# Performance work log

Hardware: AMD Instinct MI355X
Metric: run time of the kernel (lower is better)

Reference implementation:

```python
"""Hybrid streaming-encoder residual block (one layer, DEPTH = 1).

Layer structure (sandwich RMSNorm around every sub-layer):
  x <- x + 1/2 * post1( SwiGLU_1( pre1(x) ) )             macaron half-step FFN
  h  = preM(x)
  [qA fA iA gA | qB kB vB | gateA gateB] = h @ W_in       single combined input projection
  yA = HGRN2 gated linear recurrence (16 heads, 128x128 state per head)
  yB = chunked band attention (16 heads, own chunk + 8 previous chunks, rel-pos bias)
  m  = sigmoid(gateA + bA) * (yA @ W_upA) + sigmoid(gateB + bB) * (yB @ W_upB)
  x <- x + postM( m @ W_out )
  x <- x + 1/2 * post2( SwiGLU_2( pre2(x) ) )             macaron half-step FFN

Input  x: (BATCH, SEQ, D_MODEL) float32.
Output  : (BATCH, SEQ, D_MODEL).
All token mixing is chunk-causal with CHUNK = 64 frames (the recurrence is frame-causal).
"""
import jax, jax.numpy as jnp
from jax import lax
import numpy as np

D_MODEL = 4096
BATCH = 2
SEQ = 8192
DEPTH = 1

CHUNK = 64
D_FF = ((8 * D_MODEL // 3 + 127) // 128) * 128
MACARON_WEIGHT = 0.5
NORM_EPS = 1e-6

D_HGRN = D_MODEL // 2
HGRN_EXPAND = 128
HGRN_HEADS = D_HGRN // HGRN_EXPAND
HGRN_DK = HGRN_EXPAND
HGRN_DV = D_HGRN // HGRN_HEADS

D_ATTN = D_MODEL // 2
ATTN_HEADS = 16
ATTN_HEAD_DIM = D_ATTN // ATTN_HEADS
LEFT_CHUNKS = 8
BAND = (LEFT_CHUNKS + 1) * CHUNK
MAX_REL = 256

IN_SIZES = (D_HGRN, D_HGRN, D_HGRN, D_HGRN, D_ATTN, D_ATTN, D_ATTN, D_MODEL, D_MODEL)
IN_COLS = int(sum(IN_SIZES))
IN_SPLITS = tuple(int(s) for s in np.cumsum(IN_SIZES)[:-1])


def rmsnorm(x, g):
    xf = x.astype(jnp.float32)
    y = xf * lax.rsqrt(jnp.mean(xf * xf, axis=-1, keepdims=True) + NORM_EPS)
    return (y * g.astype(jnp.float32)).astype(x.dtype)


def swiglu_half_step(x, pre_g, post_g, w1, w3, w2):
    h = rmsnorm(x, pre_g)
    y = (jax.nn.silu(h @ w1) * (h @ w3)) @ w2
    return x + MACARON_WEIGHT * rmsnorm(y, post_g)


def hgrn2_mixer(q_raw, f_raw, i_raw, g_raw, lb, norm_g):
    """HGRN2: S_t = diag(f_t) S_{t-1} + (1 - f_t) i_t^T ; o_t = S_t^T q_t, chunkwise form.
    q_raw, f_raw: (B, S, H*DK); i_raw, g_raw: (B, S, H*DV); lb: (H*DK,) lower bound."""
    B, S, _ = q_raw.shape
    nc = S // CHUNK
    dtype = q_raw.dtype

    def to_chunks(t, d):
        return t.reshape(B, nc, CHUNK, HGRN_HEADS, d).transpose(1, 0, 3, 2, 4).astype(jnp.float32)

    f = lb + (1.0 - lb) * jax.nn.sigmoid(f_raw.astype(jnp.float32))
    q = to_chunks(jax.nn.silu(q_raw.astype(jnp.float32)), HGRN_DK)
    k = to_chunks(1.0 - f, HGRN_DK)
    logf = to_chunks(jnp.log(f), HGRN_DK)
    v = to_chunks(i_raw, HGRN_DV)
    tri = jnp.tril(jnp.ones((CHUNK, CHUNK), dtype=bool))[:, :, None]

    def step(state, xs):
        qc, kc, vc, lfc = xs
        a = jnp.cumsum(lfc, axis=2)
        diff = a[:, :, :, None, :] - a[:, :, None, :, :]
        decay = jnp.exp(jnp.where(tri, diff, -jnp.inf))
        scores = jnp.einsum('bhtsk,bhsk->bhts', decay * qc[:, :, :, None, :], kc)
        o = jnp.einsum('bhts,bhsv->bhtv', scores, vc)
        o = o + jnp.einsum('bhtk,bhkv->bhtv', qc * jnp.exp(a), state)
        a_last = a[:, :, -1:, :]
        new_state = jnp.exp(a_last[:, :, 0, :])[..., None] * state + jnp.einsum(
            'bhsk,bhsv->bhkv', kc * jnp.exp(a_last - a), vc)
        return new_state, o

    s0 = jnp.zeros((B, HGRN_HEADS, HGRN_DK, HGRN_DV), jnp.float32)
    _, o = lax.scan(step, s0, (q, k, v, logf))
    o = o.transpose(1, 0, 3, 2, 4).reshape(B, S, HGRN_HEADS, HGRN_DV)
    o = o * lax.rsqrt(jnp.mean(o * o, axis=-1, keepdims=True) + NORM_EPS)
    o = o * norm_g.astype(jnp.float32).reshape(HGRN_HEADS, HGRN_DV)
    o = o.reshape(B, S, D_HGRN) * jax.nn.silu(g_raw.astype(jnp.float32))
    return o.astype(dtype)


def chunk_band_attention(q_raw, k_raw, v_raw, rel_bias):
    """Each chunk attends to its own chunk and the previous LEFT_CHUNKS chunks.
    q_raw, k_raw, v_raw: (B, S, H*Dh); rel_bias: (H, 2*MAX_REL+1)."""
    B, S, _ = q_raw.shape
    nc = S // CHUNK
    pad = LEFT_CHUNKS * CHUNK

    def heads(t):
        return t.reshape(B, S, ATTN_HEADS, ATTN_HEAD_DIM).transpose(0, 2, 1, 3)

    q = heads(q_raw) * (ATTN_HEAD_DIM ** -0.5)
    k = jnp.pad(heads(k_raw), ((0, 0), (0, 0), (pad, 0), (0, 0)))
    v = jnp.pad(heads(v_raw), ((0, 0), (0, 0), (pad, 0), (0, 0)))
    q_chunks = q.reshape(B, ATTN_HEADS, nc, CHUNK, ATTN_HEAD_DIM).transpose(2, 0, 1, 3, 4)

    qi = jnp.arange(CHUNK)[:, None]
    kj = jnp.arange(BAND)[None, :]
    rel = qi - kj + pad
    bias = rel_bias.astype(jnp.float32)[:, jnp.clip(rel, -MAX_REL, MAX_REL) + MAX_REL]

    def one_chunk(args):
        c, q_blk = args
        start = c * CHUNK
        k_band = lax.dynamic_slice_in_dim(k, start, BAND, axis=2)
        v_band = lax.dynamic_slice_in_dim(v, start, BAND, axis=2)
        s = jnp.einsum('bhqd,bhkd->bhqk', q_blk, k_band).astype(jnp.float32) + bias
        s = jnp.where(kj >= pad - start, s, -jnp.inf)
        p = jax.nn.softmax(s, axis=-1).astype(v_band.dtype)
        return jnp.einsum('bhqk,bhkd->bhqd', p, v_band)

    out = lax.map(one_chunk, (jnp.arange(nc, dtype=jnp.int32), q_chunks))
    return out.transpose(1, 0, 3, 2, 4).reshape(B, S, D_ATTN)


def setup_inputs(seed: int = 0) -> dict:
    key = jax.random.key(seed)
    ks = jax.random.split(key, 20)
    f32 = jnp.float32

    def w(k, shape, fan_in):
        return jax.random.normal(k, shape, f32) * (fan_in ** -0.5)

    def gain(k, shape):
        return 1.0 + 0.1 * jax.random.normal(k, shape, f32)

    return {
        "x": jax.random.normal(ks[0], (BATCH, SEQ, D_MODEL), f32),
        "ffn1_pre_g": gain(ks[1], (DEPTH, D_MODEL)),
        "ffn1_post_g": gain(ks[2], (DEPTH, D_MODEL)),
        "ffn1_w1": w(ks[3], (DEPTH, D_MODEL, D_FF), D_MODEL),
        "ffn1_w3": w(ks[4], (DEPTH, D_MODEL, D_FF), D_MODEL),
        "ffn1_w2": w(ks[5], (DEPTH, D_FF, D_MODEL), D_FF),
        "mix_pre_g": gain(ks[6], (DEPTH, D_MODEL)),
        "mix_post_g": gain(ks[7], (DEPTH, D_MODEL)),
        "w_in": w(ks[8], (DEPTH, D_MODEL, IN_COLS), D_MODEL),
        "b_gate": 0.1 * jax.random.normal(ks[9], (DEPTH, 2, D_MODEL), f32),
        "hgrn_lb_logits": 0.5 * jax.random.normal(ks[10], (DEPTH + 1, D_HGRN), f32),
        "hgrn_norm_g": gain(ks[11], (DEPTH, D_HGRN)),
        "rel_bias": 0.2 * jax.random.normal(ks[12], (DEPTH, ATTN_HEADS, 2 * MAX_REL + 1), f32),
        "w_up_a": w(ks[13], (DEPTH, D_HGRN, D_MODEL), D_HGRN),
        "w_up_b": w(ks[14], (DEPTH, D_ATTN, D_MODEL), D_ATTN),
        "w_out": w(ks[15], (DEPTH, D_MODEL, D_MODEL), D_MODEL),
        "ffn2_pre_g": gain(ks[16], (DEPTH, D_MODEL)),
        "ffn2_post_g": gain(ks[17], (DEPTH, D_MODEL)),
        "ffn2_w1": w(ks[18], (DEPTH, D_MODEL, D_FF), D_MODEL),
        "ffn2_w3": w(ks[19], (DEPTH, D_MODEL, D_FF), D_MODEL),
        "ffn2_w2": w(jax.random.fold_in(key, 99), (DEPTH, D_FF, D_MODEL), D_FF),
    }


def reference(x, ffn1_pre_g, ffn1_post_g, ffn1_w1, ffn1_w3, ffn1_w2,
              mix_pre_g, mix_post_g, w_in, b_gate, hgrn_lb_logits, hgrn_norm_g,
              rel_bias, w_up_a, w_up_b, w_out,
              ffn2_pre_g, ffn2_post_g, ffn2_w1, ffn2_w3, ffn2_w2):
    lower_bounds = jnp.cumsum(jax.nn.softmax(hgrn_lb_logits.astype(jnp.float32), axis=0), axis=0)
    for layer in range(DEPTH):
        x = swiglu_half_step(x, ffn1_pre_g[layer], ffn1_post_g[layer],
                             ffn1_w1[layer], ffn1_w3[layer], ffn1_w2[layer])
        h = rmsnorm(x, mix_pre_g[layer])
        proj = h @ w_in[layer]
        qa, fa, ia, ga, qb, kb, vb, gate_a, gate_b = jnp.split(proj, IN_SPLITS, axis=-1)
        y_a = hgrn2_mixer(qa, fa, ia, ga, lower_bounds[layer], hgrn_norm_g[layer]) @ w_up_a[layer]
        y_b = chunk_band_attention(qb, kb, vb, rel_bias[layer]) @ w_up_b[layer]
        g_a = jax.nn.sigmoid(gate_a + b_gate[layer, 0])
        g_b = jax.nn.sigmoid(gate_b + b_gate[layer, 1])
        y = (g_a * y_a + g_b * y_b) @ w_out[layer]
        x = x + rmsnorm(y, mix_post_g[layer])
        x = swiglu_half_step(x, ffn2_pre_g[layer], ffn2_post_g[layer],
                             ffn2_w1[layer], ffn2_w3[layer], ffn2_w2[layer])
    return x
```

## Files before the change

### kernel.hip

```cpp
#include <hip/hip_runtime.h>
#include <cstdio>
#include <cstdint>
__device__ __forceinline__ int lane_now() { unsigned m = ~0u; asm volatile("" : "+s"(m)); return (int)__builtin_amdgcn_mbcnt_hi(m, __builtin_amdgcn_mbcnt_lo(m, 0u)); }
__device__ __forceinline__ void wht8(float (&v)[8]) {
#pragma unroll
    for (int h = 1; h < 8; h <<= 1)
#pragma unroll
        for (int i = 0; i < 8; i += 2 * h)
#pragma unroll
            for (int j = i; j < i + h; ++j) { const float a = v[j], b = v[j + h]; v[j] = a + b; v[j + h] = a - b; }
}
__device__ __forceinline__ void wht_x(float (&v)[8], int mask, int lane) {
    const float sg = (lane & mask) ? -1.0f : 1.0f;
#pragma unroll
    for (int i = 0; i < 8; ++i) { const float p = __shfl_xor(v[i], mask); v[i] = __builtin_fmaf(v[i], sg, p); }
}
template <int CTRL>
__device__ __forceinline__ float dpp_f(float x) { return __builtin_bit_cast(float, __builtin_amdgcn_update_dpp(0, __builtin_bit_cast(int, x), CTRL, 0xF, 0xF, true)); }
template <int CTRL>
__device__ __forceinline__ void wht_q(float (&v)[8], int mask, int lane) {
    const float sg = (lane & mask) ? -1.0f : 1.0f;
#pragma unroll
    for (int i = 0; i < 8; ++i) { const float p = dpp_f<CTRL>(v[i]); v[i] = __builtin_fmaf(v[i], sg, p); }
}
constexpr int NQ8S = 1;
__host__ __device__ constexpr int q8_seg(int s) { return NQ8S == 1 ? 1 : (s == 0 ? 1 : s == 1 ? 2 : 6); }
__host__ __device__ constexpr int bf_seg(int s) { return NQ8S == 1 ? (s == 0 ? 0 : s + 1) : (s == 0 ? 0 : s == 1 ? 3 : s == 2 ? 4 : 5); }
constexpr bool DQ1 = true, DQ2 = true;
constexpr int TAILNB = 80;
constexpr bool TAILW2 = DQ2;
namespace pg8 {
#define PG8_LAS __attribute__((address_space(3)))
typedef unsigned short bf16_t;
typedef short bf16x8 __attribute__((ext_vector_type(8)));
typedef float f32x4 __attribute__((ext_vector_type(4)));
typedef unsigned u32x4 __attribute__((ext_vector_type(4)));
typedef unsigned u32x2 __attribute__((ext_vector_type(2)));
constexpr int BM = 256, BK = 64, HALF = 128, HTB = HALF * BK * 2  , STAGE_BYTES = 8 * HTB, NXCD = 8, WGM = 4;

__host__ __device__ __forceinline__ int lds_byte(int r, int c) { const int st = (r >> 4) * 2 + (c >> 5), rr = r & 15, cc = c & 31, ob = rr * 64 + cc * 2; return st * 1024 + (ob ^ (((ob >> 9) & 1) << 5)); }
__host__ __device__ __forceinline__ void stage_rc(int b, int& R, int& C) { const int st = b / 1024, sb = b % 1024, swz = sb ^ (((sb >> 9) & 1) << 5); R = (st >> 1) * 16 + swz / 64; C = (st & 1) * 32 + (swz % 64) / 2; }
__host__ __device__ __forceinline__ int perm32(int rho) { const int n = rho >> 4, i = rho & 15; return 8 * (i >> 2) + 4 * n + (i & 3); }

struct Unit { int pm, pn; };
struct Gemm { const bf16_t* A; const bf16_t* Bt; int M, N, K; };

struct StaticOrder {
    int nM, nN, nwg, G, c, wv;
    __host__ __device__ void init(int M, int N, int G_, int c_) { nM = M / BM; nN = N / BM; nwg = nM * nN; G = G_; c = c_; }
    __host__ __device__ bool next(int i, Unit& u) const {
        const long L = (long)i * G + c; if (L >= nwg) return false;
        int wgid = (int)L; { const int q = nwg / NXCD, r = nwg % NXCD, xcd = wgid % NXCD, off = wgid / NXCD; wgid = (xcd < r ? xcd * (q + 1) : r * (q + 1) + (xcd - r) * q) + off; }
        const int nig = WGM * nN, gid = wgid / nig, fm = gid * WGM, gsz = (nM - fm) < WGM ? (nM - fm) : WGM;
        u.pm = fm + ((wgid % nig) % gsz); u.pn = (wgid % nig) / gsz; return true;
    }
    __device__ __forceinline__ void a_ready(const Unit&) const {}
    __device__ __forceinline__ void done(const Unit&) const {}
};

typedef float f32x2c_t __attribute__((ext_vector_type(2))); typedef __bf16 bf16x2c_t __attribute__((ext_vector_type(2)));
__device__ __forceinline__ unsigned cvt_pk_bf16(float lo, float hi) { f32x2c_t v = {lo, hi}; bf16x2c_t b = __builtin_convertvector(v, bf16x2c_t); return __builtin_bit_cast(unsigned, b); }
typedef unsigned u32x2_t __attribute__((ext_vector_type(2)));
__device__ __forceinline__ unsigned pk4_g8(float a, float b, float c, float d) {
// ... 132 lines not shown
#pragma unroll
            for (int n = 0; n < 2; ++n) cs[bj][n] = *(const f32x4*)(CM + brow + bj * HALF + 4 * n) * (1.0f / 127.0f);
        float sav[2][4];
#pragma unroll
        for (int ai = 0; ai < 2; ++ai)
#pragma unroll
            for (int m = 0; m < 4; ++m) sav[ai][m] = SA[row0 + ai * HALF + m * 16];
#pragma unroll
        for (int ai = 0; ai < 2; ++ai)
#pragma unroll
            for (int m = 0; m < 4; ++m) { const int row = row0 + ai * HALF + m * 16; const float sa = sav[ai][m]; bf16_t* rowp = O + (size_t)row * ldc + col0;
                float v[8];
#pragma unroll
                for (int j = 0; j < 4; ++j) { v[j] = siluf(i2f(acc[ai][0][m][0][j]) * sa * cs[0][0][j]) * (i2f(acc[ai][1][m][0][j]) * sa * cs[1][0][j]);
                                              v[4 + j] = siluf(i2f(acc[ai][0][m][1][j]) * sa * cs[0][1][j]) * (i2f(acc[ai][1][m][1][j]) * sa * cs[1][1][j]); }
                if constexpr (HAD) {
                    const int ln = fr + 16 * fq;
                    wht8(v); wht_x(v, 16, ln); wht_x(v, 32, ln);
                }
                u32x4 w; w.x = cvt_pk_bf16(v[0], v[1]); w.y = cvt_pk_bf16(v[2], v[3]); w.z = cvt_pk_bf16(v[4], v[5]); w.w = cvt_pk_bf16(v[6], v[7]);
                *(u32x4*)rowp = w; }
    }
};
struct EpiBf16Q8 {
    static constexpr bool PERM = true, AFTER_DRAIN = false; static constexpr int MID_T = -1;
    bf16_t* O; int ldc; const float* SA; const float* CM; float mul;
    __device__ __forceinline__ void operator()(const f32x4 (&acc)[2][2][4][2], const Unit& u, int wr, int wc, int fr, int fq) const {
        int row0 = u.pm * BM + wr * 64 + fr, col0 = u.pn * BM + wc * 32 + 8 * fq;
        asm volatile("" : "+v"(row0), "+v"(col0));
        f32x4 cs[2][2];
#pragma unroll
        for (int bj = 0; bj < 2; ++bj)
#pragma unroll
            for (int n = 0; n < 2; ++n) cs[bj][n] = *(const f32x4*)(CM + col0 + bj * HALF + 4 * n) * (mul / 127.0f);
#pragma unroll
        for (int ai = 0; ai < 2; ++ai)
#pragma unroll
            for (int m = 0; m < 4; ++m) { const int row = row0 + ai * HALF + m * 16; const float sa = SA[row]; bf16_t* rowp = O + (size_t)row * ldc + col0;
#pragma unroll
                for (int bj = 0; bj < 2; ++bj) { f32x4 v0, v1;
#pragma unroll
                    for (int j = 0; j < 4; ++j) { v0[j] = i2f(acc[ai][bj][m][0][j]) * sa * cs[bj][0][j]; v1[j] = i2f(acc[ai][bj][m][1][j]) * sa * cs[bj][1][j]; }
                    u32x4 w; w.x = cvt_pk_bf16(v0[0], v0[1]); w.y = cvt_pk_bf16(v0[2], v0[3]); w.z = cvt_pk_bf16(v1[0], v1[1]); w.w = cvt_pk_bf16(v1[2], v1[3]);
                    *(u32x4*)(rowp + bj * HALF) = w; } }
    }
};
struct EpiUpGate {
    static constexpr bool PERM = true, AFTER_DRAIN = false; static constexpr int MID_T = 32;
    bf16_t* O; const unsigned char* GA_; const unsigned char* GB_;
    __device__ __forceinline__ void mid(f32x4 (&acc)[2][2][4][2], const Unit& u, int wr, int wc, int fr, int fq) const {
        int row0 = u.pm * BM + wr * 64 + fr, col0 = u.pn * BM + wc * 32 + 8 * fq;
        asm volatile("" : "+v"(row0), "+v"(col0));
#pragma unroll
        for (int ai = 0; ai < 2; ++ai) {
            u32x2_t ga[4][2], gb[4][2];
#pragma unroll
            for (int m = 0; m < 4; ++m)
#pragma unroll
                for (int bj = 0; bj < 2; ++bj) { const size_t off = (size_t)(row0 + ai * HALF + m * 16) * 4096 + col0 + bj * HALF;
                    ga[m][bj] = *(const u32x2_t*)(GA_ + off); gb[m][bj] = *(const u32x2_t*)(GB_ + off); }
#pragma unroll
            for (int m = 0; m < 4; ++m)
#pragma unroll
                for (int bj = 0; bj < 2; ++bj) { const u32x2_t a = ga[m][bj], b = gb[m][bj];
                    acc[ai][bj][m][0][0] *= G8F(a.x, 0) * __builtin_amdgcn_rcpf(G8F(b.x, 0)); acc[ai][bj][m][0][1] *= G8F(a.x, 1) * __builtin_amdgcn_rcpf(G8F(b.x, 1));
                    acc[ai][bj][m][0][2] *= G8F(a.x, 2) * __builtin_amdgcn_rcpf(G8F(b.x, 2)); acc[ai][bj][m][0][3] *= G8F(a.x, 3) * __builtin_amdgcn_rcpf(G8F(b.x, 3));
                    acc[ai][bj][m][1][0] *= G8F(a.y, 0) * __builtin_amdgcn_rcpf(G8F(b.y, 0)); acc[ai][bj][m][1][1] *= G8F(a.y, 1) * __builtin_amdgcn_rcpf(G8F(b.y, 1));
// ... 165 lines not shown
#ifndef MK_N_LAUNCHES
#define MK_N_LAUNCHES 1
#endif
static_assert(MK_N_LAUNCHES == 1, "P0 carries a grid barrier inside: one-launch build only");
constexpr int BATCH = 2, SEQ = 8192, D = 4096, DFF = 11008, M = BATCH * SEQ;
constexpr int DH = 2048, NH = 16, HD = 128;
constexpr int NIN = 22528, NUP = 2 * DFF;
constexpr int NPROJ = (7 - NQ8S) * 2048, NGATE = NQ8S * 2048 + 8192;
__host__ __device__ constexpr int win_src_bf(int d) { return bf_seg(d >> 11) * 2048 + (d & 2047); }
__host__ __device__ constexpr int win_src_q8(int d) { return d < NQ8S * 2048 ? q8_seg(d >> 11) * 2048 + (d & 2047) : 14336 + (d - NQ8S * 2048); }
constexpr float NORM_EPS = 1e-6f;
constexpr int NWAVES = 8;
constexpr int NPHASE = 14;

constexpr size_t MiB = 1u << 20;
constexpr size_t WS_CTL = 0, CTL_ZERO_BYTES = 65536;
constexpr size_t WS_CMD1 = 32768, WS_CMD2 = 49152;
constexpr size_t WS_SAH = 1 * MiB + 524288;
constexpr size_t WS_HQ = 1502 * MiB;
constexpr size_t WS_CM1 = 65536, WS_CM2 = WS_CM1 + (size_t)2 * DFF * 4, WS_CMG = WS_CM2 + (size_t)2 * DFF * 4;
constexpr size_t WS_SA1 = 1 * MiB + 262144, WS_SA2 = WS_SA1 + 65536, WS_SAG = WS_SA2 + 65536;
constexpr size_t WS_LB = 1 * MiB;
constexpr size_t WS_DSEG = 1 * MiB + 65536;
constexpr size_t WS_SEND = 2 * MiB;
constexpr size_t WS_W13_1 = 18 * MiB, WS_W2_1 = 190 * MiB, WS_W13_2 = 276 * MiB, WS_W2_2 = 448 * MiB;
constexpr size_t WS_WIN = 534 * MiB, WS_WUA = 710 * MiB, WS_WUB = 726 * MiB, WS_WO = 742 * MiB;
constexpr size_t WS_XN = 774 * MiB;
constexpr size_t WS_YAB = WS_XN;
constexpr size_t WS_Y = 902 * MiB;
constexpr size_t WS_F = WS_Y, WS_QA = WS_Y + 128 * MiB, WS_IA = WS_Y + 192 * MiB, WS_T = WS_Y;
constexpr size_t WS_BIG = 1158 * MiB;
constexpr size_t WS_HID = WS_BIG, WS_GA = WS_BIG, WS_QB = WS_BIG + 64 * MiB, WS_KB = WS_BIG + 128 * MiB, WS_VB = WS_BIG + 192 * MiB, WS_GTA = WS_BIG + 256 * MiB, WS_GTB = WS_BIG + 384 * MiB;
constexpr size_t WS_MX = WS_BIG;
constexpr size_t WS_END = 1674 * MiB;
static_assert(WS_W13_1 + (size_t)NUP * D * 2 == WS_W2_1 && WS_W2_1 + (size_t)D * DFF * 2 == WS_W13_2 && WS_W13_2 + (size_t)NUP * D * 2 == WS_W2_2 && WS_W2_2 + (size_t)D * DFF * 2 == WS_WIN, "ws map (ffn weights)");
static_assert(WS_WIN + (size_t)NIN * D * 2 == WS_WUA && WS_WUA + (size_t)D * DH * 2 == WS_WUB && WS_WUB + (size_t)D * DH * 2 == WS_WO && WS_WO + (size_t)D * D * 2 == WS_XN, "ws map (mixer weights)");
static_assert(WS_XN + (size_t)M * D * 2 == WS_Y && WS_Y + (size_t)M * D * 4 == WS_BIG && WS_HID + (size_t)M * DFF * 2 == WS_HQ && WS_HQ + (size_t)M * DFF == WS_END && WS_GTB + (size_t)M * D * 2 <= WS_HQ + 168 * MiB, "ws map (activations)");
constexpr int CW_BAR = 4096;

constexpr int RING_OFF = 0, RING_BYTES = 131072;
constexpr int LDSCTL_OFF = RING_BYTES, MISC_OFF = LDSCTL_OFF + 320;
constexpr int LDS_BYTES = 147456;

#define GAS __attribute__((address_space(1)))
#define LAS __attribute__((address_space(3)))
typedef unsigned short bf16;
typedef unsigned v4u __attribute__((ext_vector_type(4)));
typedef unsigned v2u __attribute__((ext_vector_type(2)));
typedef float f32x4 __attribute__((ext_vector_type(4)));
typedef float f32x16 __attribute__((ext_vector_type(16)));
typedef short bf16x8 __attribute__((ext_vector_type(8)));
typedef short s16x4 __attribute__((ext_vector_type(4)));
typedef GAS unsigned gu32;
#define RLX_AGENT __ATOMIC_RELAXED, __HIP_MEMORY_SCOPE_AGENT
#define LDS_WAIT() asm volatile("s_waitcnt lgkmcnt(0)" ::: "memory")
#define VM_WAIT() asm volatile("s_waitcnt vmcnt(0)" ::: "memory")
__device__ __forceinline__ unsigned f2bf(float f) { unsigned u = __builtin_bit_cast(unsigned, f); return (u + 0x7fffu + ((u >> 16) & 1u)) >> 16; }
__device__ __forceinline__ unsigned pk2(float lo, float hi) { return pg8::cvt_pk_bf16(lo, hi); }
__device__ __forceinline__ float bflo(unsigned u) { return __uint_as_float(u << 16); }
__device__ __forceinline__ float bfhi(unsigned u) { return __uint_as_float(u & 0xffff0000u); }
#define XB_TMO      128
#define XB_XCNT(j)  (256  + 64 * (j))
#define XB_XSUB(j)  (1280 + 64 * (j))
#define XB_XGEN(j)  (2304 + 64 * (j))
#define XB_TOP      3328
#define XB_TOPGEN   3392
#define XCD_BAR_WORDS 3456
#define XB_SPIN_CAP (1u << 18)

__device__ __forceinline__ unsigned xb_ld(unsigned* p)              { return __hip_atomic_load(p, __ATOMIC_RELAXED, __HIP_MEMORY_SCOPE_AGENT); }
// ... 167 lines not shown
    for (int it = it0; it < nit; it += step) {
        const int kb = it / nblk, nb = it % nblk, k0 = 64 * kb, n0 = 32 * nb;
#pragma unroll
        for (int i = 0; i < 32; ++i) scr[(2 * i + (lane >> 5)) * 33 + (lane & 31)] = v[i];
        float inv[4];
#pragma unroll
        for (int j = 0; j < 4; ++j) inv[j] = cmn[j] > 0.f ? 127.0f / cmn[j] : 0.f;
        const int nx = it + step;
        if (nx < nit) { const int kb2 = nx / nblk, nb2 = nx % nblk; const float* src = W + (size_t)(64 * kb2 + (lane >> 5)) * D + 32 * nb2 + (lane & 31);
#pragma unroll
            for (int i = 0; i < 32; ++i) v[i] = src[(size_t)(2 * i) * D];
            if constexpr (QUANT) {
#pragma unroll
                for (int j = 0; j < 4; ++j) cmn[j] = __uint_as_float(CMX[32 * nb2 + (lane >> 3) + 8 * j]); } }
        LDS_WAIT(); asm volatile("" ::: "memory");
        const int c = lane & 7;
#pragma unroll
        for (int j = 0; j < 4; ++j) { const int n = (lane >> 3) + 8 * j; const LAS float* sp = scr + (8 * c) * 33 + n;
            float t[8];
#pragma unroll
            for (int i = 0; i < 8; ++i) t[i] = sp[i * 33];
            wht8(t); wht_q<0xB1>(t, 1, lane); wht_q<0x4E>(t, 2, lane);
            if constexpr (!QUANT) {
                float mx = fmaxf(fmaxf(fmaxf(fabsf(t[0]), fabsf(t[1])), fmaxf(fabsf(t[2]), fabsf(t[3]))), fmaxf(fmaxf(fabsf(t[4]), fabsf(t[5])), fmaxf(fabsf(t[6]), fabsf(t[7]))));
                mx = fmaxf(mx, dpp_f<0xB1>(mx)); mx = fmaxf(mx, dpp_f<0x4E>(mx)); mx = fmaxf(mx, dpp_f<0x104>(mx));
                if (c == 0) (void)__hip_atomic_fetch_max(CMX + n0 + n, __float_as_uint(mx), RLX_AGENT);
            } else {
                const float iv = inv[j];
                v2u o; o.x = pk4_i8(t[0] * iv, t[1] * iv, t[2] * iv, t[3] * iv); o.y = pk4_i8(t[4] * iv, t[5] * iv, t[6] * iv, t[7] * iv);
                *(GAS v2u*)(WT8 + (size_t)(n0 + n) * DFF + k0 + 8 * c) = o; }
        }
        LDS_WAIT(); asm volatile("" ::: "memory");
    }
}
__device__ __forceinline__ void hid_row_to_q8(const bf16* hrow, unsigned char* qrow, float* sa, int lane) {
    const GAS v2u* h4 = (const GAS v2u*)hrow + lane; GAS unsigned* o4 = (GAS unsigned*)qrow + lane;
    v2u hv[43];
#pragma unroll
    for (int i = 0; i < 43; ++i) hv[i] = h4[64 * i];
    float am = 0.f;
#pragma unroll
    for (int i = 0; i < 43; ++i) am = fmaxf(fmaxf(am, fmaxf(fabsf(bflo(hv[i].x)), fabsf(bfhi(hv[i].x)))), fmaxf(fabsf(bflo(hv[i].y)), fabsf(bfhi(hv[i].y))));
    am = wave_max(am); const float inv = am > 0.f ? 127.0f / am : 0.f;
    if (lane == 0) *sa = am * (1.0f / 127.0f);
#pragma unroll
    for (int i = 0; i < 43; ++i) { const v2u w = hv[i]; o4[64 * i] = pk4_i8(bflo(w.x) * inv, bfhi(w.x) * inv, bflo(w.y) * inv, bfhi(w.y) * inv); }
}
__device__ __forceinline__ void wg_q8_item_h(const float* __restrict__ W, int N, int n0, unsigned char* __restrict__ WT8, int dst_row0, float* CM, LAS unsigned char* lds, int wave, int lane) {
    LAS float* cmL = (LAS float*)(lds + MISC_OFF + 1024);
    LAS float* cfin = cmL + 256;
    v2u rp[8][4];
    {   f32x4 mx = (f32x4){0.f, 0.f, 0.f, 0.f};
        const int g = lane >> 3, q = lane & 7;
        const float* src = W + (size_t)(512 * wave + 4 * g) * N + n0 + 4 * q;
#pragma unroll 4
        for (int it = 0; it < 8; ++it) {
            f32x4 v[4];
#pragma unroll
            for (int j = 0; j < 4; ++j) v[j] = *(const GAS f32x4*)(src + (size_t)(32 * it + j) * N);
#pragma unroll
            for (int j = 0; j < 4; ++j) { mx.x = fmaxf(mx.x, fabsf(v[j].x)); mx.y = fmaxf(mx.y, fabsf(v[j].y)); mx.z = fmaxf(mx.z, fabsf(v[j].z)); mx.w = fmaxf(mx.w, fabsf(v[j].w)); }
            const int gr = (64 * wave + 8 * it + g) ^ (q << 1);
#pragma unroll
            for (int c = 0; c < 4; ++c) { v2u o; o.x = pg8::cvt_pk_bf16(v[0][c], v[1][c]); o.y = pg8::cvt_pk_bf16(v[2][c], v[3][c]); *(LAS v2u*)(lds + (4 * q + c) * 4096 + gr * 8) = o; }
        }
#pragma unroll
// ... 377 lines not shown
}

struct Args { const float* in[21]; float* out; unsigned char* ws; int ph_lo, ph_hi, li, pad; };
__global__ void __launch_bounds__(NWAVES * 64, 2) mk_fwd(Args args) {
    extern __shared__ __attribute__((aligned(16))) unsigned char lds_raw[];
    LAS unsigned char* lds = (LAS unsigned char*)lds_raw;
    volatile LAS unsigned* MISC = (volatile LAS unsigned*)(lds + MISC_OFF);
    const int wave = __builtin_amdgcn_readfirstlane(threadIdx.x >> 6);
#define TID_HERE() const int lane = lane_now(), tid = wave * 64 + lane; (void)tid; (void)lane
    const int G = gridDim.x;
    unsigned char* ws = args.ws;
    gu32* ctl = (gu32*)(ws + WS_CTL);
    { TID_HERE(); for (int u = tid; u < (LDS_BYTES - LDSCTL_OFF) / 4; u += NWAVES * 64) ((LAS unsigned*)(lds + LDSCTL_OFF))[u] = 0u; }
    __syncthreads();
    XcdBarrier bar; bar.bar = (unsigned*)(ctl + CW_BAR); bar.x = 0; bar.st = nullptr; bar.w0 = (wave == 0);
    if (MK_N_LAUNCHES == 1) bar = xcd_barrier_post((unsigned*)(ctl + CW_BAR), MISC + 8, wave == 0);
#define GRID_BAR() do { if (MK_N_LAUNCHES == 1) xcd_barrier(bar); } while (0)
    const int lo = args.ph_lo, hi = args.ph_hi;
#define IN(k) (lo <= (k) && (k) < hi)
#define BOTH(k) (IN(k) && IN((k) + 1))
    const float* x = args.in[0]; float* out = args.out;
    bf16* W13_1 = (bf16*)(ws + WS_W13_1); bf16* W2_1 = (bf16*)(ws + WS_W2_1); bf16* W13_2 = (bf16*)(ws + WS_W13_2); bf16* W2_2 = (bf16*)(ws + WS_W2_2);
    bf16* WIN = (bf16*)(ws + WS_WIN); bf16* WUAB = (bf16*)(ws + WS_WUA); bf16* WO = (bf16*)(ws + WS_WO);
    bf16* XN = (bf16*)(ws + WS_XN); bf16* Y = (bf16*)(ws + WS_Y); bf16* HID = (bf16*)(ws + WS_HID);
    float* LB = (float*)(ws + WS_LB);
    bf16* X1B = (bf16*)(ws + WS_W13_1);
    unsigned char* XQG = ws + WS_W2_1;
    unsigned char* XQF = (unsigned char*)(ws + WS_XN);
    unsigned char* WGQ = ws + WS_WIN + (size_t)NPROJ * D * 2;
    unsigned char* W13Q_1 = ws + WS_W13_1; unsigned char* W13Q_2 = ws + WS_W13_2;
    float* CM1 = (float*)(ws + WS_CM1); float* CM2 = (float*)(ws + WS_CM2); float* CMG = (float*)(ws + WS_CMG);
    float* SA1 = (float*)(ws + WS_SA1); float* SA2 = (float*)(ws + WS_SA2); float* SAG = (float*)(ws + WS_SAG);
    unsigned* CMD1 = (unsigned*)(ws + WS_CMD1); unsigned* CMD2 = (unsigned*)(ws + WS_CMD2); float* SAH = (float*)(ws + WS_SAH);
    unsigned char* HQ = ws + WS_HQ;
    bf16* XB = (bf16*)(ws + WS_Y + 128 * MiB);
    unsigned char* W2Q_1 = ws + WS_W2_1; unsigned char* W2Q_2 = ws + WS_W2_2;
    bf16* X2B = (bf16*)(ws + WS_WIN);
    const int gw = blockIdx.x * NWAVES + wave, NGW = G * NWAVES;

    if (IN(0)) {
        TID_HERE();
        LAS float* scr = (LAS float*)(lds + RING_OFF + wave * 16384);
        constexpr int I_2 = (DFF / 64) * (D / 32), I_IN = (D / 64) * (NPROJ / 32), I_U = (DH / 64) * (D / 32), I_O = (D / 64) * (D / 32);
        constexpr int Q_G = DFF / 32, Q_8 = NGATE / 32;
        if constexpr (DQ1 || DQ2) {
            if constexpr (DQ2) { constexpr int nb0 = TAILW2 ? TAILNB : 0, nbn = D / 32 - nb0; for (int it = gw; it < (DFF / 64) * nbn; it += NGW) w2_had_item<false>(args.in[20], nullptr, CMD2, it, scr, lane, nb0, nbn); }
            if constexpr (DQ1) for (int it = gw; it < I_2; it += NGW) w2_had_item<false>(args.in[5], nullptr, CMD1, it, scr, lane);
            GRID_BAR();
            if constexpr (DQ1) for (int it = gw; it < I_2; it += NGW) w2_had_item<true>(args.in[5], W2Q_1, CMD1, it, scr, lane);
        }
        __syncthreads();
        for (int it = blockIdx.x; it < 4 * Q_G + Q_8; it += G) {
            if (it < 4 * Q_G) { const int mat = it / Q_G, n0 = 32 * (it % Q_G);
                const float* W = mat == 0 ? args.in[3] : mat == 1 ? args.in[4] : mat == 2 ? args.in[18] : args.in[19];
                wg_q8_item_h(W, DFF, n0, mat < 2 ? W13Q_1 : W13Q_2, 256 * (n0 >> 7) + (n0 & 127) + 128 * (mat & 1), mat < 2 ? CM1 : CM2, lds, wave, lane); }
            else { const int d0 = 32 * (it - 4 * Q_G); wg_q8_item_h(args.in[8], NIN, win_src_q8(d0), WGQ, d0, CMG, lds, wave, lane); }
        }
        {
            constexpr int NA = 2 * I_2 + I_IN + 2 * I_U + I_O;
            for (int it = gw; it < NA; it += NGW) {
                int r = it;
                if (r < I_2) { if constexpr (!DQ1) tr_plain(args.in[5], DFF, D, W2_1, r, scr, lane); continue; } r -= I_2;
                if (r < I_2) { if constexpr (DQ2) { constexpr int nb0 = TAILW2 ? TAILNB : 0, nbn = D / 32 - nb0; if (r < (DFF / 64) * nbn) w2_had_item<true>(args.in[20], W2Q_2, CMD2, r, scr, lane, nb0, nbn); } else tr_plain(args.in[20], DFF, D, W2_2, r, scr, lane); continue; } r -= I_2;
                if (r < I_IN) { const int kb = r / (NPROJ / 32), nb = r % (NPROJ / 32); tr_item(args.in[8], D, NIN, WIN, 64 * kb, win_src_bf(32 * nb), 32 * nb, scr, lane); continue; } r -= I_IN;
                if (r < I_U) { const int kb = r / (D / 32), nb = r % (D / 32); tr_item(args.in[13], D, D, WUAB, 64 * kb, 32 * nb, 32 * nb, scr, lane, 64 * kb); continue; } r -= I_U;
                if (r < I_U) { const int kb = r / (D / 32), nb = r % (D / 32); tr_item(args.in[14], D, D, WUAB, 64 * kb, 32 * nb, 32 * nb, scr, lane, DH + 64 * kb); continue; } r -= I_U;
                tr_plain(args.in[15], D, D, WO, r, scr, lane);
            }
            if (blockIdx.x == 0) { for (int i = tid; i < DH; i += NWAVES * 64) { const float l0 = args.in[10][i], l1 = args.in[10][DH + i]; LB[i] = 1.0f / (1.0f + __expf(l1 - l0)); } }
            for (int m = gw; m < M; m += NGW) rms_row_to_q8(x + (size_t)m * D, args.in[1], XQF + (size_t)m * D, SA1 + m, lane, XB + (size_t)m * D);
        }
        if (BOTH(0)) GRID_BAR();
    }
    if (IN(1)) {
        pg8::Gemm g{(const bf16*)XQF, (const bf16*)W13Q_1, M, NUP, D / 2}; pg8::StaticOrder S; S.init(M, NUP, G, (int)blockIdx.x); S.wv = wave;
        pg8::EpiSwigluQ8T<DQ1> E{HID, DFF, SA1, CM1};
        pg8::gemm_phase<pg8::EpiSwigluQ8T<DQ1>, pg8::StaticOrder, true, true, true>(lds + RING_OFF, g, S, E);
        if constexpr (TAILW2) {
            const int nun = (M / 256) * (NUP / 256), tailc = nun % G, base = tailc ? tailc : 0, NI = G - base;
            if ((int)blockIdx.x >= base) { TID_HERE(); LAS float* scr = (LAS float*)(lds + RING_OFF + wave * 16384);
                w2_had_stream<false>(args.in[20], nullptr, CMD2, ((int)blockIdx.x - base) * NWAVES + wave, NI * NWAVES, (DFF / 64) * TAILNB, scr, lane, TAILNB); } }
        if (BOTH(1)) GRID_BAR();
        if constexpr (DQ1) { TID_HERE(); for (int m = gw; m < M; m += NGW) hid_row_to_q8(HID + (size_t)m * DFF, HQ + (size_t)m * DFF, SAH + m, lane); GRID_BAR(); }
    }
    if (IN(2)) {
        if constexpr (DQ1) { pg8::Gemm g{(const bf16*)HQ, (const bf16*)W2Q_1, M, D, DFF / 2}; pg8::StaticOrder S; S.init(M, D, G, (int)blockIdx.x); S.wv = wave;
            pg8::EpiBf16Q8 E{Y, D, SAH, (const float*)CMD1, 1.0f / 32.0f};
            pg8::gemm_phase<pg8::EpiBf16Q8, pg8::StaticOrder, true, true, true>(lds + RING_OFF, g, S, E); }
        else { pg8::Gemm g{HID, W2_1, M, D, DFF}; pg8::StaticOrder S; S.init(M, D, G, (int)blockIdx.x); S.wv = wave;
            pg8::EpiBf16Plain E{Y, D};
            pg8::gemm_phase<pg8::EpiBf16Plain, pg8::StaticOrder, true, true>(lds + RING_OFF, g, S, E); }
        if (BOTH(2)) GRID_BAR();
    }
    if (IN(3)) {
        TID_HERE();
        for (int m = gw; m < M; m += NGW) post_row<true, true, true, true, true>(Y + (size_t)m * D, XB + (size_t)m * D, X1B + (size_t)m * D, args.in[2], 0.5f, args.in[6], XN + (size_t)m * D, lane, XQG + (size_t)m * D, SAG + m);
        if (BOTH(3)) GRID_BAR();
    }
    if (IN(4)) {
        { pg8::Gemm g{(const bf16*)XQG, (const bf16*)WGQ, M, NGATE, D / 2}; pg8::StaticOrder S; S.init(M, NGATE, G, (int)blockIdx.x); S.wv = wave;
          pg8::EpiGatesQ8 E{(bf16*)(ws + WS_GTA), (bf16*)(ws + WS_GTB), (float*)(ws + WS_F), LB, args.in[9], SAG, CMG,
                            (bf16*)(ws + WS_QA), (bf16*)(ws + WS_IA), (bf16*)(ws + WS_GA), (bf16*)(ws + WS_QB), (bf16*)(ws + WS_KB), (bf16*)(ws + WS_VB), 0.08838834764831845f * 1.4426950408889634f};
          pg8::gemm_phase<pg8::EpiGatesQ8, pg8::StaticOrder, true, true, true>(lds + RING_OFF, g, S, E); }
        { pg8::Gemm g{XN, WIN, M, NPROJ, D}; pg8::StaticOrder S; S.init(M, NPROJ, G, (int)blockIdx.x); S.wv = wave;
          pg8::EpiProj E{(bf16*)(ws + WS_QA), (bf16*)(ws + WS_IA), (bf16*)(ws + WS_GA), (bf16*)(ws + WS_QB), (bf16*)(ws + WS_KB), (bf16*)(ws + WS_VB),
                         0.08838834764831845f * 1.4426950408889634f};
          pg8::gemm_phase<pg8::EpiProj, pg8::StaticOrder, true, true>(lds + RING_OFF, g, S, E); }
        if (BOTH(4)) GRID_BAR();
    }
    const HgT HT{(const float*)(ws + WS_F), (const bf16*)(ws + WS_QA), (const bf16*)(ws + WS_IA), (const bf16*)(ws + WS_GA), args.in[11], (float*)(ws + WS_SEND), (float*)(ws + WS_DSEG), (bf16*)(ws + WS_YAB)};
    if (IN(5)) {
        TID_HERE();
        for (int it = blockIdx.x; it < 32 * HG_NSEG; it += G) { const int bh = it >> 3, seg = it & 7; if (seg < HG_NSEG - 1) hgrn2_item<false>(HT, lds, bh, seg, tid); }
        const AtT AT{(const bf16*)(ws + WS_QB), (const bf16*)(ws + WS_KB), (const bf16*)(ws + WS_VB), args.in[12], (bf16*)(ws + WS_YAB) + DH};
        for (int it = blockIdx.x; it < 1024; it += G) attn_item(AT, lds, it & 31, it >> 5, tid);
        if (BOTH(5)) GRID_BAR();
    }
    if (IN(6)) {
        TID_HERE();
        for (int it = blockIdx.x; it < 32 * HG_NSEG; it += G) hgrn2_item<true>(HT, lds, it >> 3, it & 7, tid);
        if (BOTH(6)) GRID_BAR();
    }
    if (IN(7)) {
        pg8::Gemm g{(const bf16*)(ws + WS_YAB), WUAB, M, D, D}; pg8::StaticOrder S; S.init(M, D, G, (int)blockIdx.x); S.wv = wave;
        pg8::EpiUpGate E{(bf16*)(ws + WS_MX), (const unsigned char*)(ws + WS_GTA), (const unsigned char*)(ws + WS_GTB)};
        pg8::gemm_phase<pg8::EpiUpGate, pg8::StaticOrder, true, true>(lds + RING_OFF, g, S, E);
        if (BOTH(7)) GRID_BAR();
    }
    if (IN(9)) {
        pg8::Gemm g{(const bf16*)(ws + WS_MX), WO, M, D, D}; pg8::StaticOrder S; S.init(M, D, G, (int)blockIdx.x); S.wv = wave;
        pg8::EpiBf16Plain E{Y, D};
        pg8::gemm_phase<pg8::EpiBf16Plain, pg8::StaticOrder, true, true>(lds + RING_OFF, g, S, E);
        if (BOTH(9)) GRID_BAR();
    }
    if (IN(10)) {
        TID_HERE();
        for (int m = gw; m < M; m += NGW) post_row<true, true, true, false, true>(Y + (size_t)m * D, X1B + (size_t)m * D, X2B + (size_t)m * D, args.in[7], 1.0f, args.in[16], nullptr, lane, XQF + (size_t)m * D, SA2 + m);
        if (BOTH(10)) GRID_BAR();
    }
    if (IN(11)) {
        pg8::Gemm g{(const bf16*)XQF, (const bf16*)W13Q_2, M, NUP, D / 2}; pg8::StaticOrder S; S.init(M, NUP, G, (int)blockIdx.x); S.wv = wave;
        pg8::EpiSwigluQ8T<DQ2> E{HID, DFF, SA2, CM2};
        pg8::gemm_phase<pg8::EpiSwigluQ8T<DQ2>, pg8::StaticOrder, true, true, true>(lds + RING_OFF, g, S, E);
        if constexpr (TAILW2) {
            const int nun = (M / 256) * (NUP / 256), tailc = nun % G, base = tailc ? tailc : 0, NI = G - base;
            if ((int)blockIdx.x >= base) { TID_HERE(); LAS float* scr = (LAS float*)(lds + RING_OFF + wave * 16384);
                w2_had_stream<true>(args.in[20], W2Q_2, CMD2, ((int)blockIdx.x - base) * NWAVES + wave, NI * NWAVES, (DFF / 64) * TAILNB, scr, lane, TAILNB); } }
        if (BOTH(11)) GRID_BAR();
        if constexpr (DQ2) { TID_HERE(); for (int m = gw; m < M; m += NGW) hid_row_to_q8(HID + (size_t)m * DFF, HQ + (size_t)m * DFF, SAH + m, lane); GRID_BAR(); }
    }
    if (IN(12)) {
        if constexpr (DQ2) { pg8::Gemm g{(const bf16*)HQ, (const bf16*)W2Q_2, M, D, DFF / 2}; pg8::StaticOrder S; S.init(M, D, G, (int)blockIdx.x); S.wv = wave;
            pg8::EpiBf16Q8 E{Y, D, SAH, (const float*)CMD2, 1.0f / 32.0f};
            pg8::gemm_phase<pg8::EpiBf16Q8, pg8::StaticOrder, true, true, true>(lds + RING_OFF, g, S, E); }
        else { pg8::Gemm g{HID, W2_2, M, D, DFF}; pg8::StaticOrder S; S.init(M, D, G, (int)blockIdx.x); S.wv = wave;
            pg8::EpiBf16Plain E{Y, D};
            pg8::gemm_phase<pg8::EpiBf16Plain, pg8::StaticOrder, true, true>(lds + RING_OFF, g, S, E); }
        if (BOTH(12)) GRID_BAR();
    }
    if (IN(13)) {
        TID_HERE();
        for (int m = gw; m < M; m += NGW) post_row<false, true, false>(Y + (size_t)m * D, X2B + (size_t)m * D, out + (size_t)m * D, args.in[17], 0.5f, nullptr, nullptr, lane);
    }
#undef IN
#undef BOTH
#undef GRID_BAR
}

extern "C" void kernel_launch(void* const* d_in, const int* in_sizes, int n_in, void* d_out, int out_size, void* d_ws, size_t ws_size, hipStream_t stream) {
    static int grid = 0;
    if (grid == 0) {
        if (n_in != 21 || in_sizes[0] != M * D || out_size != M * D || ws_size < WS_END) { fprintf(stderr, "kernel_launch: unexpected shapes: n_in %d, in0 %d, out %d, ws %zu (need %zu); nothing launched\n", n_in, n_in > 0 ? in_sizes[0] : -1, out_size, ws_size, (size_t)WS_END); grid = -1; return; }
        int dev = 0, cus = 0, per_cu = 0;
        if (hipGetDevice(&dev) != hipSuccess || hipDeviceGetAttribute(&cus, hipDeviceAttributeMultiprocessorCount, dev) != hipSuccess) { fprintf(stderr, "kernel_launch: device query failed\n"); grid = -1; return; }
        if (hipFuncSetAttribute((const void*)mk_fwd, hipFuncAttributeMaxDynamicSharedMemorySize, LDS_BYTES) != hipSuccess) { fprintf(stderr, "kernel_launch: hipFuncSetAttribute failed\n"); grid = -1; return; }
        if (hipOccupancyMaxActiveBlocksPerMultiprocessor(&per_cu, (const void*)mk_fwd, NWAVES * 64, LDS_BYTES) != hipSuccess || per_cu < 1)
            fprintf(stderr, "kernel_launch: note: occupancy query reports %d workgroups per CU\n", per_cu);
        (void)hipGetLastError();
        grid = cus;
    }
    if (grid < 0) return;
    if (hipMemsetAsync((char*)d_ws + WS_CTL, 0, CTL_ZERO_BYTES, stream) != hipSuccess) { fprintf(stderr, "kernel_launch: memset failed\n"); return; }
    Args a{};
    for (int i = 0; i < 21; ++i) a.in[i] = (const float*)d_in[i];
    a.out = (float*)d_out; a.ws = (unsigned char*)d_ws;
    for (int li = 0; li < MK_N_LAUNCHES; ++li) {
// ... 8 lines not shown
```

Before: 7.635 ms.

## Split W2 Hadamard prep into rotate-to-bf16 and deferred int8 quantize in GEMM tail

Replaces the fused W2 Hadamard-plus-int8-quantize prep (and the separate pre-barrier CMD pass) with two steps. First, the weight-transpose phase writes Hadamard-rotated bf16 W2 rows to workspace. Then the idle blocks in the W13 GEMM tail quantize those rows to int8 with per-row scales, reusing the activation quantizer. The aim is to drop a grid barrier and the separate scale pass, and to move quantization into otherwise idle tail time. The cost is extra workspace (an 86 MiB buffer, with W2R_1 aliased onto the HQ buffer) and extra bf16 write/read traffic. The scale convention also changes from integer-coded CMD with a division by 127 to float scales.

```diff
diff --git a/kernel.hip b/kernel.hip
--- a/kernel.hip
+++ b/kernel.hip
@@ -27,8 +27,9 @@
 __host__ __device__ constexpr int q8_seg(int s) { return NQ8S == 1 ? 1 : (s == 0 ? 1 : s == 1 ? 2 : 6); }
 __host__ __device__ constexpr int bf_seg(int s) { return NQ8S == 1 ? (s == 0 ? 0 : s + 1) : (s == 0 ? 0 : s == 1 ? 3 : s == 2 ? 4 : 5); }
 constexpr bool DQ1 = true, DQ2 = true;
+constexpr bool W2ROT = true;
 constexpr int TAILNB = 80;
-constexpr bool TAILW2 = DQ2;
+constexpr bool TAILW2 = DQ2 && !W2ROT;
 namespace pg8 {
 #define PG8_LAS __attribute__((address_space(3)))
 typedef unsigned short bf16_t;
@@ -227,7 +228,7 @@
 #pragma unroll
         for (int bj = 0; bj < 2; ++bj)
 #pragma unroll
-            for (int n = 0; n < 2; ++n) cs[bj][n] = *(const f32x4*)(CM + col0 + bj * HALF + 4 * n) * (mul / 127.0f);
+            for (int n = 0; n < 2; ++n) cs[bj][n] = *(const f32x4*)(CM + col0 + bj * HALF + 4 * n) * mul;
 #pragma unroll
         for (int ai = 0; ai < 2; ++ai)
 #pragma unroll
@@ -459,10 +460,11 @@
 constexpr size_t WS_BIG = 1158 * MiB;
 constexpr size_t WS_HID = WS_BIG, WS_GA = WS_BIG, WS_QB = WS_BIG + 64 * MiB, WS_KB = WS_BIG + 128 * MiB, WS_VB = WS_BIG + 192 * MiB, WS_GTA = WS_BIG + 256 * MiB, WS_GTB = WS_BIG + 384 * MiB;
 constexpr size_t WS_MX = WS_BIG;
-constexpr size_t WS_END = 1674 * MiB;
+constexpr size_t WS_W2R2 = 1674 * MiB;
+constexpr size_t WS_END = 1760 * MiB;
 static_assert(WS_W13_1 + (size_t)NUP * D * 2 == WS_W2_1 && WS_W2_1 + (size_t)D * DFF * 2 == WS_W13_2 && WS_W13_2 + (size_t)NUP * D * 2 == WS_W2_2 && WS_W2_2 + (size_t)D * DFF * 2 == WS_WIN, "ws map (ffn weights)");
 static_assert(WS_WIN + (size_t)NIN * D * 2 == WS_WUA && WS_WUA + (size_t)D * DH * 2 == WS_WUB && WS_WUB + (size_t)D * DH * 2 == WS_WO && WS_WO + (size_t)D * D * 2 == WS_XN, "ws map (mixer weights)");
-static_assert(WS_XN + (size_t)M * D * 2 == WS_Y && WS_Y + (size_t)M * D * 4 == WS_BIG && WS_HID + (size_t)M * DFF * 2 == WS_HQ && WS_HQ + (size_t)M * DFF == WS_END && WS_GTB + (size_t)M * D * 2 <= WS_HQ + 168 * MiB, "ws map (activations)");
+static_assert(WS_XN + (size_t)M * D * 2 == WS_Y && WS_Y + (size_t)M * D * 4 == WS_BIG && WS_HID + (size_t)M * DFF * 2 == WS_HQ && WS_HQ + (size_t)M * DFF == WS_W2R2 && WS_W2R2 + (size_t)D * DFF * 2 == WS_END && WS_GTB + (size_t)M * D * 2 <= WS_HQ + 168 * MiB, "ws map (activations)");
 constexpr int CW_BAR = 4096;
 
 constexpr int RING_OFF = 0, RING_BYTES = 131072;
@@ -696,6 +698,22 @@
         }
         LDS_WAIT(); asm volatile("" ::: "memory");
     }
+}
+__device__ __forceinline__ void w2_rot_item(const float* __restrict__ W, bf16* __restrict__ W2R, int r, LAS float* scr, int lane) {
+    const int nblk = D / 32, kb = r / nblk, nb = r % nblk, k0 = 64 * kb, n0 = 32 * nb;
+#pragma unroll 8
+    for (int i = 0; i < 32; ++i) { const int kk = 2 * i + (lane >> 5); scr[kk * 33 + (lane & 31)] = W[(size_t)(k0 + kk) * D + n0 + (lane & 31)]; }
+    LDS_WAIT(); asm volatile("" ::: "memory");
+    const int c = lane & 7;
+#pragma unroll
+    for (int j = 0; j < 4; ++j) { const int n = (lane >> 3) + 8 * j; const LAS float* sp = scr + (8 * c) * 33 + n;
+        float t[8];
+#pragma unroll
+        for (int i = 0; i < 8; ++i) t[i] = sp[i * 33];
+        wht8(t); wht_q<0xB1>(t, 1, lane); wht_q<0x4E>(t, 2, lane);
+        v4u o; o.x = pk2(t[0], t[1]); o.y = pk2(t[2], t[3]); o.z = pk2(t[4], t[5]); o.w = pk2(t[6], t[7]);
+        *(GAS v4u*)(W2R + (size_t)(n0 + n) * DFF + k0 + 8 * c) = o; }
+    LDS_WAIT(); asm volatile("" ::: "memory");
 }
 __device__ __forceinline__ void hid_row_to_q8(const bf16* hrow, unsigned char* qrow, float* sa, int lane) {
     const GAS v2u* h4 = (const GAS v2u*)hrow + lane; GAS unsigned* o4 = (GAS unsigned*)qrow + lane;
@@ -1139,6 +1157,8 @@
     float* CM1 = (float*)(ws + WS_CM1); float* CM2 = (float*)(ws + WS_CM2); float* CMG = (float*)(ws + WS_CMG);
     float* SA1 = (float*)(ws + WS_SA1); float* SA2 = (float*)(ws + WS_SA2); float* SAG = (float*)(ws + WS_SAG);
     unsigned* CMD1 = (unsigned*)(ws + WS_CMD1); unsigned* CMD2 = (unsigned*)(ws + WS_CMD2); float* SAH = (float*)(ws + WS_SAH);
+    float* CMD1f = (float*)(ws + WS_CMD1); float* CMD2f = (float*)(ws + WS_CMD2);
+    bf16* W2R_1 = (bf16*)(ws + WS_HQ); bf16* W2R_2 = (bf16*)(ws + WS_W2R2);
     unsigned char* HQ = ws + WS_HQ;
     bf16* XB = (bf16*)(ws + WS_Y + 128 * MiB);
     unsigned char* W2Q_1 = ws + WS_W2_1; unsigned char* W2Q_2 = ws + WS_W2_2;
@@ -1150,7 +1170,7 @@
         LAS float* scr = (LAS float*)(lds + RING_OFF + wave * 16384);
         constexpr int I_2 = (DFF / 64) * (D / 32), I_IN = (D / 64) * (NPROJ / 32), I_U = (DH / 64) * (D / 32), I_O = (D / 64) * (D / 32);
         constexpr int Q_G = DFF / 32, Q_8 = NGATE / 32;
-        if constexpr (DQ1 || DQ2) {
+        if constexpr ((DQ1 || DQ2) && !W2ROT) {
             if constexpr (DQ2) { constexpr int nb0 = TAILW2 ? TAILNB : 0, nbn = D / 32 - nb0; for (int it = gw; it < (DFF / 64) * nbn; it += NGW) w2_had_item<false>(args.in[20], nullptr, CMD2, it, scr, lane, nb0, nbn); }
             if constexpr (DQ1) for (int it = gw; it < I_2; it += NGW) w2_had_item<false>(args.in[5], nullptr, CMD1, it, scr, lane);
             GRID_BAR();
@@ -1167,8 +1187,8 @@
             constexpr int NA = 2 * I_2 + I_IN + 2 * I_U + I_O;
             for (int it = gw; it < NA; it += NGW) {
                 int r = it;
-                if (r < I_2) { if constexpr (!DQ1) tr_plain(args.in[5], DFF, D, W2_1, r, scr, lane); continue; } r -= I_2;
-                if (r < I_2) { if constexpr (DQ2) { constexpr int nb0 = TAILW2 ? TAILNB : 0, nbn = D / 32 - nb0; if (r < (DFF / 64) * nbn) w2_had_item<true>(args.in[20], W2Q_2, CMD2, r, scr, lane, nb0, nbn); } else tr_plain(args.in[20], DFF, D, W2_2, r, scr, lane); continue; } r -= I_2;
+                if (r < I_2) { if constexpr (W2ROT) w2_rot_item(args.in[5], W2R_1, r, scr, lane); else if constexpr (!DQ1) tr_plain(args.in[5], DFF, D, W2_1, r, scr, lane); continue; } r -= I_2;
+                if (r < I_2) { if constexpr (W2ROT) w2_rot_item(args.in[20], W2R_2, r, scr, lane); else if constexpr (DQ2) { constexpr int nb0 = TAILW2 ? TAILNB : 0, nbn = D / 32 - nb0; if (r < (DFF / 64) * nbn) w2_had_item<true>(args.in[20], W2Q_2, CMD2, r, scr, lane, nb0, nbn); } else tr_plain(args.in[20], DFF, D, W2_2, r, scr, lane); continue; } r -= I_2;
                 if (r < I_IN) { const int kb = r / (NPROJ / 32), nb = r % (NPROJ / 32); tr_item(args.in[8], D, NIN, WIN, 64 * kb, win_src_bf(32 * nb), 32 * nb, scr, lane); continue; } r -= I_IN;
                 if (r < I_U) { const int kb = r / (D / 32), nb = r % (D / 32); tr_item(args.in[13], D, D, WUAB, 64 * kb, 32 * nb, 32 * nb, scr, lane, 64 * kb); continue; } r -= I_U;
                 if (r < I_U) { const int kb = r / (D / 32), nb = r % (D / 32); tr_item(args.in[14], D, D, WUAB, 64 * kb, 32 * nb, 32 * nb, scr, lane, DH + 64 * kb); continue; } r -= I_U;
@@ -1183,6 +1203,10 @@
         pg8::Gemm g{(const bf16*)XQF, (const bf16*)W13Q_1, M, NUP, D / 2}; pg8::StaticOrder S; S.init(M, NUP, G, (int)blockIdx.x); S.wv = wave;
         pg8::EpiSwigluQ8T<DQ1> E{HID, DFF, SA1, CM1};
         pg8::gemm_phase<pg8::EpiSwigluQ8T<DQ1>, pg8::StaticOrder, true, true, true>(lds + RING_OFF, g, S, E);
+        if constexpr (W2ROT) {
+            const int nun = (M / 256) * (NUP / 256), tailc = nun % G, base = tailc ? tailc : 0, NI = G - base;
+            if ((int)blockIdx.x >= base) { TID_HERE();
+                for (int n = ((int)blockIdx.x - base) * NWAVES + wave; n < D; n += NI * NWAVES) hid_row_to_q8(W2R_1 + (size_t)n * DFF, W2Q_1 + (size_t)n * DFF, CMD1f + n, lane); } }
         if constexpr (TAILW2) {
             const int nun = (M / 256) * (NUP / 256), tailc = nun % G, base = tailc ? tailc : 0, NI = G - base;
             if ((int)blockIdx.x >= base) { TID_HERE(); LAS float* scr = (LAS float*)(lds + RING_OFF + wave * 16384);
@@ -1192,7 +1216,7 @@
     }
     if (IN(2)) {
         if constexpr (DQ1) { pg8::Gemm g{(const bf16*)HQ, (const bf16*)W2Q_1, M, D, DFF / 2}; pg8::StaticOrder S; S.init(M, D, G, (int)blockIdx.x); S.wv = wave;
-            pg8::EpiBf16Q8 E{Y, D, SAH, (const float*)CMD1, 1.0f / 32.0f};
+            pg8::EpiBf16Q8 E{Y, D, SAH, CMD1f, 1.0f / 32.0f};
             pg8::gemm_phase<pg8::EpiBf16Q8, pg8::StaticOrder, true, true, true>(lds + RING_OFF, g, S, E); }
         else { pg8::Gemm g{HID, W2_1, M, D, DFF}; pg8::StaticOrder S; S.init(M, D, G, (int)blockIdx.x); S.wv = wave;
             pg8::EpiBf16Plain E{Y, D};
@@ -1249,6 +1273,10 @@
         pg8::Gemm g{(const bf16*)XQF, (const bf16*)W13Q_2, M, NUP, D / 2}; pg8::StaticOrder S; S.init(M, NUP, G, (int)blockIdx.x); S.wv = wave;
         pg8::EpiSwigluQ8T<DQ2> E{HID, DFF, SA2, CM2};
         pg8::gemm_phase<pg8::EpiSwigluQ8T<DQ2>, pg8::StaticOrder, true, true, true>(lds + RING_OFF, g, S, E);
+        if constexpr (W2ROT) {
+            const int nun = (M / 256) * (NUP / 256), tailc = nun % G, base = tailc ? tailc : 0, NI = G - base;
+            if ((int)blockIdx.x >= base) { TID_HERE();
+                for (int n = ((int)blockIdx.x - base) * NWAVES + wave; n < D; n += NI * NWAVES) hid_row_to_q8(W2R_2 + (size_t)n * DFF, W2Q_2 + (size_t)n * DFF, CMD2f + n, lane); } }
         if constexpr (TAILW2) {
             const int nun = (M / 256) * (NUP / 256), tailc = nun % G, base = tailc ? tailc : 0, NI = G - base;
             if ((int)blockIdx.x >= base) { TID_HERE(); LAS float* scr = (LAS float*)(lds + RING_OFF + wave * 16384);
@@ -1258,7 +1286,7 @@
     }
     if (IN(12)) {
         if constexpr (DQ2) { pg8::Gemm g{(const bf16*)HQ, (const bf16*)W2Q_2, M, D, DFF / 2}; pg8::StaticOrder S; S.init(M, D, G, (int)blockIdx.x); S.wv = wave;
-            pg8::EpiBf16Q8 E{Y, D, SAH, (const float*)CMD2, 1.0f / 32.0f};
+            pg8::EpiBf16Q8 E{Y, D, SAH, CMD2f, 1.0f / 32.0f};
             pg8::gemm_phase<pg8::EpiBf16Q8, pg8::StaticOrder, true, true, true>(lds + RING_OFF, g, S, E); }
         else { pg8::Gemm g{HID, W2_2, M, D, DFF}; pg8::StaticOrder S; S.init(M, D, G, (int)blockIdx.x); S.wv = wave;
             pg8::EpiBf16Plain E{Y, D};
```

Measured after the change: 7.605 ms (median of 2 runs). No clear change (-0.4%).
